# Performance work log

Measured on AMD Instinct MI355X. Metric: run time of the kernel, lower is better.

Reference implementation:

```python
import math
import jax, jax.numpy as jnp
from jax import lax
import numpy as np

D_MODEL = 1024
BATCH = 16
SEQ = 256
DEPTH = 2
DEC_BATCH = 2
DEC_SEQ = 1024
PAST_LEN = 512

GRID_W = 64
HEAD_DIM = 64
MIX_A = D_MODEL // 2
MIX_B = D_MODEL // 4
MIX_C = D_MODEL - MIX_A - MIX_B
N_HEADS_A = MIX_A // (2 * HEAD_DIM)
KEY_DIM_B = HEAD_DIM
VAL_DIM_B = HEAD_DIM
N_HEADS_B = MIX_B // VAL_DIM_B
N_HEADS_C = MIX_C // HEAD_DIM
N_KV_C = N_HEADS_C // 2
GQA_GROUP = N_HEADS_C // N_KV_C
D_FF = 4 * D_MODEL
Q_BLOCK = 128
CHUNK = 64
ROPE_THETA = 10000.0
ROPE_AXIS_PAIRS = HEAD_DIM // 4
ALPHA = (2 * DEPTH) ** 0.25
BETA = (8 * DEPTH) ** -0.25
LN_EPS = 1e-6
RMS_EPS = 1e-6
F_MIN = 1e-6
PROJ_SIZES = (MIX_A, MIX_A, MIX_A,
              N_HEADS_B * KEY_DIM_B, N_HEADS_B * KEY_DIM_B,
              N_HEADS_B * KEY_DIM_B,
              N_HEADS_B * VAL_DIM_B, N_HEADS_B * VAL_DIM_B,
              MIX_C, N_KV_C * HEAD_DIM, N_KV_C * HEAD_DIM)
N_IN = sum(PROJ_SIZES)


def _layernorm(x, g, b):
    xf = x.astype(jnp.float32)
    mu = jnp.mean(xf, axis=-1, keepdims=True)
    var = jnp.mean(jnp.square(xf - mu), axis=-1, keepdims=True)
    return ((xf - mu) * lax.rsqrt(var + LN_EPS)).astype(x.dtype) * g + b


def _rmsnorm(x, g):
    xf = x.astype(jnp.float32)
    y = xf * lax.rsqrt(jnp.mean(jnp.square(xf), axis=-1, keepdims=True) + RMS_EPS)
    return y.astype(x.dtype) * g


def _axial_rope_tables(n_tokens):
    rows = n_tokens // GRID_W
    row = jnp.repeat(jnp.arange(rows, dtype=jnp.float32), GRID_W)
    col = (jnp.arange(rows * GRID_W) % GRID_W).astype(jnp.float32)
    inv = ROPE_THETA ** (-jnp.arange(ROPE_AXIS_PAIRS, dtype=jnp.float32) / ROPE_AXIS_PAIRS)
    ang = jnp.concatenate([row[:, None] * inv, col[:, None] * inv], axis=-1)
    return jnp.cos(ang), jnp.sin(ang)


def _apply_rope(x, cos, sin):
    shp = x.shape
    bshape = (1, cos.shape[0]) + (1,) * (x.ndim - 3) + (cos.shape[1],)
    c, s = cos.reshape(bshape), sin.reshape(bshape)
    xf = x.astype(jnp.float32).reshape(shp[:-1] + (HEAD_DIM // 2, 2))
    x1, x2 = xf[..., 0], xf[..., 1]
    out = jnp.stack([x1 * c - x2 * s, x1 * s + x2 * c], axis=-1)
    return out.reshape(shp).astype(x.dtype)


def _query_block_sweep(fn, q):
    B, T = q.shape[:2]
    nb = T // Q_BLOCK
    qb = jnp.moveaxis(q.reshape((B, nb, Q_BLOCK) + q.shape[2:]), 1, 0)
    out = jnp.moveaxis(lax.map(fn, qb), 0, 1)
    return out.reshape((B, T) + out.shape[3:])


def _diff_attn_block(qb, k, v, lam):
    s = jnp.einsum('bqhmd,bkhmd->bhmqk', qb, k).astype(jnp.float32) * HEAD_DIM ** -0.5
    p = jax.nn.softmax(s, axis=-1)
    w = p[:, :, 0] - lam * p[:, :, 1]
    return jnp.einsum('bhqk,bkhe->bqhe', w.astype(v.dtype), v)


def _gqa_block(qb, k, v):
    s = jnp.einsum('bqngd,bknd->bngqk', qb, k).astype(jnp.float32) * HEAD_DIM ** -0.5
    p = jax.nn.softmax(s, axis=-1).astype(v.dtype)
    return jnp.einsum('bngqk,bknd->bqngd', p, v)


def _log_forget(x, lb):
    lb = lb.astype(jnp.float32)
    f = lb + (1.0 - lb) * jax.nn.sigmoid(x.astype(jnp.float32))
    return jnp.log(jnp.maximum(f, F_MIN))


def _hgrn2_scan(q, k, v, g, s0):
    B, T, H, DK = q.shape
    DV = v.shape[-1]
    nc = T // CHUNK

    def chunks(a):
        a = a.astype(jnp.float32).reshape((B, nc, CHUNK) + a.shape[2:])
        return jnp.moveaxis(a, 1, 0)

    causal = jnp.tril(jnp.ones((CHUNK, CHUNK), dtype=bool))[None, :, :, None, None]

    def step(S, xs):
        qc, kc, vc, gc = xs
        b = jnp.cumsum(gc, axis=1)
        o_inter = jnp.einsum('bthk,bhkv->bthv', qc * jnp.exp(b), S)
        diff = b[:, :, None] - b[:, None, :]
        decay = jnp.where(causal, jnp.exp(jnp.where(causal, diff, 0.0)), 0.0)
        attn = jnp.einsum('bthk,bshk,btshk->bths', qc, kc, decay)
        o_intra = jnp.einsum('bths,bshv->bthv', attn, vc)
        b_end = b[:, -1]
        S = jnp.exp(b_end)[..., None] * S + jnp.einsum(
            'bshk,bshv->bhkv', kc * jnp.exp(b_end[:, None] - b), vc)
        return S, o_inter + o_intra

    s_fin, o = lax.scan(step, s0.astype(jnp.float32), (chunks(q), chunks(k), chunks(v), chunks(g)))
    return jnp.moveaxis(o, 0, 1).reshape(B, T, H, DV), s_fin


def _token_mixer(h, lp, li, rope, ctx):
    B, T, _ = h.shape
    z = h @ lp['w_in']
    qa, ka, va, qb, fb_f, fb_b, ib, gb, qc, kc, vc = jnp.split(
        z, np.cumsum(PROJ_SIZES)[:-1].tolist(), axis=-1)
    qa = qa.reshape(B, T, N_HEADS_A, 2, HEAD_DIM)
    ka = ka.reshape(B, T, N_HEADS_A, 2, HEAD_DIM)
    va = va.reshape(B, T, N_HEADS_A, 2 * HEAD_DIM)
    qc = _rmsnorm(qc.reshape(B, T, N_HEADS_C, HEAD_DIM), lp['qnorm_g'])
    kc = _rmsnorm(kc.reshape(B, T, N_KV_C, HEAD_DIM), lp['knorm_g'])
    vc = vc.reshape(B, T, N_KV_C, HEAD_DIM)
    if ctx is None:
        ka_all, va_all, kc_all, vc_all = ka, va, kc, vc
        s0_f = s0_b = jnp.zeros((B, N_HEADS_B, KEY_DIM_B, VAL_DIM_B), jnp.float32)
    else:
        cos, sin = rope
        qa = _apply_rope(qa, cos, sin)
        qc = _apply_rope(qc, cos, sin)
        ka_all = jnp.concatenate([_apply_rope(ka, cos, sin), ctx[0]], axis=1)
        va_all = jnp.concatenate([va, ctx[1]], axis=1)
        kc_all = jnp.concatenate([_apply_rope(kc, cos, sin), ctx[2]], axis=1)
        vc_all = jnp.concatenate([vc, ctx[3]], axis=1)
        s0_f, s0_b = ctx[4], ctx[5]

    lam_init = 0.8 - 0.6 * math.exp(-0.3 * li)
    lam = (jnp.exp(jnp.sum(lp['lam_q1'].astype(jnp.float32) * lp['lam_k1'].astype(jnp.float32)))
           - jnp.exp(jnp.sum(lp['lam_q2'].astype(jnp.float32) * lp['lam_k2'].astype(jnp.float32)))
           + lam_init)
    oa = _query_block_sweep(lambda q: _diff_attn_block(q, ka_all, va_all, lam), qa)
    oa = _rmsnorm(oa, lp['subln_g']) * (1.0 - lam_init)

    g_f = _log_forget(fb_f, lp['lb_fwd']).reshape(B, T, N_HEADS_B, KEY_DIM_B)
    g_b = _log_forget(fb_b, lp['lb_bwd']).reshape(B, T, N_HEADS_B, KEY_DIM_B)
    qb = jax.nn.silu(qb).reshape(B, T, N_HEADS_B, KEY_DIM_B)
    vb = ib.reshape(B, T, N_HEADS_B, VAL_DIM_B)
    flip = lambda a: jnp.flip(a, axis=1)
    o_f, s_f = _hgrn2_scan(qb, -jnp.expm1(g_f), vb, g_f, s0_f)
    o_b, s_b = _hgrn2_scan(flip(qb), -jnp.expm1(flip(g_b)), flip(vb), flip(g_b), s0_b)
    ob = (o_f + flip(o_b)).astype(h.dtype)
    ob = _rmsnorm(ob, lp['gnorm_g']) * jax.nn.silu(gb.reshape(B, T, N_HEADS_B, VAL_DIM_B))

    oc = _query_block_sweep(lambda q: _gqa_block(q, kc_all, vc_all),
                            qc.reshape(B, T, N_KV_C, GQA_GROUP, HEAD_DIM))

    mixed = jnp.concatenate([oa.reshape(B, T, MIX_A), ob.reshape(B, T, MIX_B),
                             oc.reshape(B, T, MIX_C)], axis=-1)
    own = (ka, va, kc, vc, s_f.astype(h.dtype), s_b.astype(h.dtype))
    return mixed @ lp['w_out'], own


def _layer(x, mod, lp, li, rope, ctx):
    sh1, sc1, g1, sh2, sc2, g2 = jnp.split(mod, 6, axis=-1)
    m, own = _token_mixer(x * (1.0 + sc1) + sh1, lp, li, rope, ctx)
    x = _layernorm(ALPHA * x + g1 * m, lp['ln1_g'], lp['ln1_b'])
    hid = jnp.square(jax.nn.relu((x * (1.0 + sc2) + sh2) @ lp['w_ff1']))
    x = _layernorm(ALPHA * x + g2 * (hid @ lp['w_ff2']), lp['ln2_g'], lp['ln2_b'])
    return x, own


def setup_inputs(seed: int = 0) -> dict:
    key = jax.random.key(seed)
    ks = jax.random.split(key, 32)
    f32 = jnp.float32
    nrm = lambda k, shape, s=1.0: s * jax.random.normal(k, shape, f32)
    return {
        'x_prompt': nrm(ks[0], (BATCH, SEQ, D_MODEL)),
        'x_sample': nrm(ks[1], (DEC_BATCH, DEC_SEQ, D_MODEL)),
        'cache_a_k': nrm(ks[2], (DEC_BATCH, DEPTH, PAST_LEN, N_HEADS_A, 2, HEAD_DIM)),
        'cache_a_v': nrm(ks[3], (DEC_BATCH, DEPTH, PAST_LEN, N_HEADS_A, 2 * HEAD_DIM)),
        'cache_c_k': nrm(ks[4], (DEC_BATCH, DEPTH, PAST_LEN, N_KV_C, HEAD_DIM)),
        'cache_c_v': nrm(ks[5], (DEC_BATCH, DEPTH, PAST_LEN, N_KV_C, HEAD_DIM)),
        'state_b_fwd': nrm(ks[6], (DEC_BATCH, DEPTH, N_HEADS_B, KEY_DIM_B, VAL_DIM_B)),
        'state_b_bwd': nrm(ks[7], (DEC_BATCH, DEPTH, N_HEADS_B, KEY_DIM_B, VAL_DIM_B)),
        'c': nrm(ks[8], (DEC_BATCH, D_MODEL)),
        'c_ctx': nrm(ks[9], (D_MODEL,)),
        'w_ada': nrm(ks[10], (DEPTH, D_MODEL, 6 * D_MODEL), 0.5 * D_MODEL ** -0.5),
        'b_ada': nrm(ks[11], (DEPTH, 6 * D_MODEL), 0.02),
        'w_in': nrm(ks[12], (DEPTH, D_MODEL, N_IN), D_MODEL ** -0.5),
        'w_out': nrm(ks[13], (DEPTH, MIX_A + MIX_B + MIX_C, D_MODEL), BETA * (MIX_A + MIX_B + MIX_C) ** -0.5),
        'lam_q1': nrm(ks[14], (DEPTH, HEAD_DIM), 0.1),
        'lam_k1': nrm(ks[15], (DEPTH, HEAD_DIM), 0.1),
        'lam_q2': nrm(ks[16], (DEPTH, HEAD_DIM), 0.1),
        'lam_k2': nrm(ks[17], (DEPTH, HEAD_DIM), 0.1),
        'subln_g': 1.0 + nrm(ks[18], (DEPTH, 2 * HEAD_DIM), 0.02),
        'lb_logits_fwd': nrm(ks[19], (DEPTH, N_HEADS_B * KEY_DIM_B), 0.5),
        'lb_logits_bwd': nrm(ks[20], (DEPTH, N_HEADS_B * KEY_DIM_B), 0.5),
        'gnorm_g': 1.0 + nrm(ks[21], (DEPTH, VAL_DIM_B), 0.02),
        'qnorm_g': 1.0 + nrm(ks[22], (DEPTH, HEAD_DIM), 0.02),
        'knorm_g': 1.0 + nrm(ks[23], (DEPTH, HEAD_DIM), 0.02),
        'ln1_g': 1.0 + nrm(ks[24], (DEPTH, D_MODEL), 0.02),
        'ln1_b': nrm(ks[25], (DEPTH, D_MODEL), 0.02),
        'ln2_g': 1.0 + nrm(ks[26], (DEPTH, D_MODEL), 0.02),
        'ln2_b': nrm(ks[27], (DEPTH, D_MODEL), 0.02),
        'w_ff1': nrm(ks[28], (DEPTH, D_MODEL, D_FF), D_MODEL ** -0.5),
        'w_ff2': nrm(ks[29], (DEPTH, D_FF, D_MODEL), BETA * D_FF ** -0.5),
    }


def reference(x_prompt, x_sample, cache_a_k, cache_a_v, cache_c_k, cache_c_v, state_b_fwd,
              state_b_bwd, c, c_ctx, w_ada, b_ada, w_in, w_out, lam_q1, lam_k1, lam_q2, lam_k2,
              subln_g, lb_logits_fwd, lb_logits_bwd, gnorm_g, qnorm_g, knorm_g, ln1_g, ln1_b,
              ln2_g, ln2_b, w_ff1, w_ff2):
    sm_f = jax.nn.softmax(lb_logits_fwd.astype(jnp.float32), axis=0)
    sm_b = jax.nn.softmax(lb_logits_bwd.astype(jnp.float32), axis=0)
# ... rest of the reference not shown
```

## Files before the change

### kernel.hip

```cpp
#include <hip/hip_runtime.h>
#include <hip/hip_cooperative_groups.h>
#include <stdint.h>
#include <stdio.h>
namespace cg = cooperative_groups;

#ifndef MULTI_LAUNCH
#define MULTI_LAUNCH 0
#endif

#define DI __device__ __forceinline__
typedef unsigned short u16;
using bf16x8 = __attribute__((ext_vector_type(8))) short;
using f32x4 = __attribute__((ext_vector_type(4))) float;
typedef __bf16 bf2_t __attribute__((ext_vector_type(2)));
typedef float f2_t __attribute__((ext_vector_type(2)));

constexpr int D = 1024, NTOK = 6144, NCTX = 4096, NIN = 3328, DFF = 4096;
constexpr float ALPHA = 1.41421356237309515f;
constexpr float LOG2E = 1.44269504088896341f;
constexpr int LDS_BYTES = 75776;
constexpr int NPHASE = 18;

constexpr size_t O_WTIN = 0;
constexpr size_t O_WTOUT = O_WTIN + (size_t)2 * NIN * D * 2;
constexpr size_t O_WTFF1 = O_WTOUT + (size_t)2 * D * D * 2;
constexpr size_t O_WTFF2 = O_WTFF1 + (size_t)2 * DFF * D * 2;
constexpr size_t O_MODS = O_WTFF2 + (size_t)2 * D * DFF * 2;
constexpr size_t O_ROPE = O_MODS + (size_t)2 * 3 * 6144 * 4;
constexpr size_t O_QA = O_ROPE + (size_t)1024 * 32 * 2 * 4;
constexpr size_t O_KACTX = O_QA + (size_t)NTOK * 512 * 2;
constexpr size_t O_KALAT = O_KACTX + (size_t)NCTX * 512 * 2;
constexpr size_t O_VTACTX = O_KALAT + (size_t)2 * 2 * 1536 * 512 * 2;
constexpr size_t O_VTALAT = O_VTACTX + (size_t)16 * 4 * 128 * 256 * 2;
constexpr size_t O_QC = O_VTALAT + (size_t)2 * 2 * 4 * 128 * 1536 * 2;
constexpr size_t O_KCCTX = O_QC + (size_t)NTOK * 256 * 2;
constexpr size_t O_KCLAT = O_KCCTX + (size_t)NCTX * 128 * 2;
constexpr size_t O_VTCCTX = O_KCLAT + (size_t)2 * 2 * 1536 * 128 * 2;
constexpr size_t O_VTCLAT = O_VTCCTX + (size_t)16 * 2 * 64 * 256 * 2;
constexpr size_t O_KV = O_VTCLAT + (size_t)2 * 2 * 2 * 64 * 1536 * 2;
constexpr size_t O_DEC = O_KV + (size_t)768 * 4096 * 4;
constexpr size_t O_MIXED = O_DEC + (size_t)768 * 64 * 4;
constexpr size_t O_XPRE1 = O_MIXED + (size_t)NTOK * 1024 * 2;
constexpr size_t O_ST1 = O_XPRE1 + (size_t)NTOK * 1024 * 4;
constexpr size_t O_XPRE2 = O_ST1 + (size_t)NTOK * 32 * 4;
constexpr size_t O_ST2 = O_XPRE2 + (size_t)NTOK * 1024 * 4;
constexpr size_t O_ABF = O_ST2 + (size_t)NTOK * 32 * 4;
constexpr size_t O_HQ = O_ABF + (size_t)NTOK * 1024 * 2;
constexpr size_t O_HGF = O_HQ + (size_t)NTOK * 256 * 4;
constexpr size_t O_HGB = O_HGF + (size_t)NTOK * 256 * 4;
constexpr size_t O_HI = O_HGB + (size_t)NTOK * 256 * 4;
constexpr size_t O_HSG = O_HI + (size_t)NTOK * 256 * 4;
constexpr size_t O_OI = O_HSG + (size_t)NTOK * 256 * 4;
constexpr size_t O_QE = O_OI + (size_t)2 * NTOK * 256 * 4;
constexpr size_t O_END1 = O_QE + (size_t)2 * NTOK * 256 * 4;
constexpr size_t O_HID = O_HQ;
constexpr size_t O_END2 = O_HID + (size_t)NTOK * 4096 * 2;
static_assert(O_END2 <= O_END1, "HID alias must fit");
static_assert(O_END1 <= (size_t)256 * 1024 * 1024, "workspace too big");

constexpr size_t OUT_YP = 0, OUT_YS = 4194304, OUT_AK = 6291456, OUT_AV = 10485760, OUT_CK = 14680064,
                 OUT_CV = 15728640, OUT_SF = 16777216, OUT_SB = 17301504;

struct P {
  const float* in[30];
  float* out;
  char* ws;
};

DI unsigned pack2(float a, float b) {
  f2_t v = {a, b};
  bf2_t r = __builtin_convertvector(v, bf2_t);
  return __builtin_bit_cast(unsigned, r);
}
DI u16 f2bf(float x) { return (u16)(pack2(x, 0.f) & 0xffffu); }
DI float ex2(float x) { return __builtin_amdgcn_exp2f(x); }
DI float siluf(float x) { return x / (1.f + expf(-x)); }
DI float shx(float v, int m) { return __shfl_xor(v, m, 64); }
DI float red16(float x) {
  x += __builtin_bit_cast(float, __builtin_amdgcn_update_dpp(0, __builtin_bit_cast(int, x), 0xB1, 0xF, 0xF, true));
  x += __builtin_bit_cast(float, __builtin_amdgcn_update_dpp(0, __builtin_bit_cast(int, x), 0x4E, 0xF, 0xF, true));
  x += __builtin_bit_cast(float, __builtin_amdgcn_update_dpp(0, __builtin_bit_cast(int, x), 0x141, 0xF, 0xF, true));
  x += __builtin_bit_cast(float, __builtin_amdgcn_update_dpp(0, __builtin_bit_cast(int, x), 0x140, 0xF, 0xF, true));
  return x;
}
DI float xor1(float x) { return __builtin_bit_cast(float, __builtin_amdgcn_update_dpp(0, __builtin_bit_cast(int, x), 0xB1, 0xF, 0xF, true)); }
DI int ltid() { int t = threadIdx.x; asm volatile("" : "+v"(t)); return t; }
#define MFMA16(a, b, c) __builtin_amdgcn_mfma_f32_16x16x32_bf16((a), (b), (c), 0, 0, 0)

DI void p0_mod(const P& p, int item, char* smem) {
  float* ssilu = (float*)smem;
  float* red = ssilu + 3072;
  const int tid = ltid();
  __syncthreads();
  for (int i = tid; i < 3072; i += 256) {
    int w = i >> 10, k = i & 1023;
    float v = (w == 0) ? p.in[9][k] : p.in[8][(w - 1) * 1024 + k];
    ssilu[i] = siluf(v);
  }
  __syncthreads();
  const int li = item / 96, j0 = (item % 96) * 64;
  const int c4 = tid & 15, kp = tid >> 4;
  const float* W = p.in[10] + (size_t)li * 1024 * 6144 + j0 + c4 * 4;
  float4 a0 = {0, 0, 0, 0}, a1 = a0, a2 = a0;
#pragma unroll 4
  for (int kk = 0; kk < 64; ++kk) {
    int k = kp * 64 + kk;
    float4 w4 = *(const float4*)(W + (size_t)k * 6144);
    float s0 = ssilu[k], s1 = ssilu[1024 + k], s2 = ssilu[2048 + k];
    a0.x += s0 * w4.x; a0.y += s0 * w4.y; a0.z += s0 * w4.z; a0.w += s0 * w4.w;
    a1.x += s1 * w4.x; a1.y += s1 * w4.y; a1.z += s1 * w4.z; a1.w += s1 * w4.w;
    a2.x += s2 * w4.x; a2.y += s2 * w4.y; a2.z += s2 * w4.z; a2.w += s2 * w4.w;
  }
  *(float4*)(red + (kp * 3 + 0) * 64 + c4 * 4) = a0;
  *(float4*)(red + (kp * 3 + 1) * 64 + c4 * 4) = a1;
  *(float4*)(red + (kp * 3 + 2) * 64 + c4 * 4) = a2;
  __syncthreads();
  if (tid < 192) {
    int w = tid >> 6, c = tid & 63;
    float s = p.in[11][li * 6144 + j0 + c];
    for (int q = 0; q < 16; ++q) s += red[(q * 3 + w) * 64 + c];
    ((float*)(p.ws + O_MODS))[(li * 3 + w) * 6144 + j0 + c] = s;
  }
}

DI void p0_rope(const P& p, int item) {
  float* R = (float*)(p.ws + O_ROPE);
  for (int i = ltid(); i < 4096; i += 256) {
    int idx = item * 4096 + i;
    int t = idx >> 5, pp = idx & 31;
    float inv = powf(10000.f, -(float)(pp & 15) / 16.f);
    float pos = (pp < 16) ? (float)(t >> 6) : (float)(t & 63);
    float ang = pos * inv;
    R[idx * 2] = cosf(ang);
    R[idx * 2 + 1] = sinf(ang);
  }
}

DI void p0_copyk(const P& p, int item, bool isA) {
  const int W = isA ? 512 : 128;
  const float* src = isA ? p.in[2] : p.in[4];
  u16* dst = (u16*)(p.ws + (isA ? O_KALAT : O_KCLAT));
  for (int i = 0; i < 4; ++i) {
    size_t e = (size_t)item * 4096 + (size_t)(ltid() + 256 * i) * 4;
    float4 v = *(const float4*)(src + e);
    int c = (int)(e % W);
    size_t r = e / W;
    int pp = (int)(r % 512);
    int bl = (int)(r / 512);
    int b = bl >> 1, li = bl & 1;
    uint2 o;
    o.x = pack2(v.x, v.y);
    o.y = pack2(v.z, v.w);
    *(uint2*)(dst + ((size_t)((li * 2 + b) * 1536 + 1024 + pp)) * W + c) = o;
  }
}

DI void transpose_tile(const float* src, int sstride, u16* dst, int dstride, char* smem) {
  float* t = (float*)smem;
  const int tid = ltid();
  __syncthreads();
#pragma unroll
  for (int i = 0; i < 4; ++i) {
    int idx = tid + 256 * i;
    int r = idx >> 4, c4 = idx & 15;
    float4 v = *(const float4*)(src + (size_t)r * sstride + c4 * 4);
    float* q = t + r * 65 + c4 * 4;
    q[0] = v.x; q[1] = v.y; q[2] = v.z; q[3] = v.w;
  }
  __syncthreads();
  const int c = tid >> 2, rs = tid & 3;
  unsigned o[8];
#pragma unroll
  for (int e = 0; e < 8; ++e) {
    float a = t[(rs * 16 + 2 * e) * 65 + c], b = t[(rs * 16 + 2 * e + 1) * 65 + c];
    o[e] = pack2(a, b);
  }
  uint4* dp = (uint4*)(dst + (size_t)c * dstride + rs * 16);
  dp[0] = make_uint4(o[0], o[1], o[2], o[3]);
  dp[1] = make_uint4(o[4], o[5], o[6], o[7]);
}

DI void phase0(const P& p, char* smem) {
  constexpr int N_MOD = 192, N_ROPE = 8, N_AK = 256, N_CK = 64;
  constexpr int T_IN = 1664, T_OUT = 512, T_FF1 = 2048, T_FF2 = 2048, T_AV = 256, T_CV = 64;
  constexpr int B_ROPE = N_MOD, B_AK = B_ROPE + N_ROPE, B_CK = B_AK + N_AK, B_T = B_CK + N_CK;
  constexpr int TOTAL = B_T + T_IN + T_OUT + T_FF1 + T_FF2 + T_AV + T_CV;
  for (int it = blockIdx.x; it < TOTAL; it += gridDim.x) {
    if (it < B_ROPE) p0_mod(p, it, smem);
    else if (it < B_AK) p0_rope(p, it - B_ROPE);
    else if (it < B_CK) p0_copyk(p, it - B_AK, true);
    else if (it < B_T) p0_copyk(p, it - B_CK, false);
    else {
      int t = it - B_T;
      if (t < T_IN) {
        int li = t / 832, r = t % 832, kt = r / 52, nt = r % 52;
        transpose_tile(p.in[12] + (size_t)li * 1024 * NIN + (size_t)(kt * 64) * NIN + nt * 64, NIN,
                       (u16*)(p.ws + O_WTIN) + (size_t)li * NIN * 1024 + (size_t)(nt * 64) * 1024 + kt * 64, 1024, smem);
      } else if ((t -= T_IN) < T_OUT) {
        int li = t / 256, r = t % 256, kt = r / 16, nt = r % 16;
        transpose_tile(p.in[13] + (size_t)li * 1024 * 1024 + (size_t)(kt * 64) * 1024 + nt * 64, 1024,
                       (u16*)(p.ws + O_WTOUT) + (size_t)li * 1024 * 1024 + (size_t)(nt * 64) * 1024 + kt * 64, 1024, smem);
      } else if ((t -= T_OUT) < T_FF1) {
        int li = t / 1024, r = t % 1024, kt = r / 64, nt = r % 64;
        transpose_tile(p.in[28] + (size_t)li * 1024 * DFF + (size_t)(kt * 64) * DFF + nt * 64, DFF,
                       (u16*)(p.ws + O_WTFF1) + (size_t)li * DFF * 1024 + (size_t)(nt * 64) * 1024 + kt * 64, 1024, smem);
      } else if ((t -= T_FF1) < T_FF2) {
        int li = t / 1024, r = t % 1024, kt = r / 16, nt = r % 16;
        transpose_tile(p.in[29] + (size_t)li * DFF * 1024 + (size_t)(kt * 64) * 1024 + nt * 64, 1024,
                       (u16*)(p.ws + O_WTFF2) + (size_t)li * 1024 * DFF + (size_t)(nt * 64) * DFF + kt * 64, DFF, smem);
      } else if ((t -= T_FF2) < T_AV) {
        int bl = t / 64, r = t % 64, pt = r / 8, ct = r % 8;
        int b = bl >> 1, li = bl & 1;
        transpose_tile(p.in[3] + ((size_t)bl * 512 + pt * 64) * 512 + ct * 64, 512,
                       (u16*)(p.ws + O_VTALAT) + ((size_t)(li * 2 + b) * 512 + ct * 64) * 1536 + 1024 + pt * 64, 1536, smem);
      } else {
        t -= T_AV;
        int bl = t / 16, r = t % 16, pt = r / 2, ct = r % 2;
        int b = bl >> 1, li = bl & 1;
        transpose_tile(p.in[5] + ((size_t)bl * 512 + pt * 64) * 128 + ct * 64, 128,
                       (u16*)(p.ws + O_VTCLAT) + ((size_t)(li * 2 + b) * 128 + ct * 64) * 1536 + 1024 + pt * 64, 1536, smem);
      }
    }
  }
}

struct GA {
  const float* alo;
  const float* ahi;
  const float* stats;
  const float* lng;
  const float* lnb;
  const float* mods;
  int sc_off, sh_off;
  const u16* a16;
  const u16* bt;
  int K, N;
  float* xout;
  float* sout;
  u16* hid;
};

DI void epi_inproj(const P& p, int li, f32x4 (&acc)[4][4], int R0, int C0);

typedef unsigned u32x4 __attribute__((ext_vector_type(4)));
typedef unsigned u32x2 __attribute__((ext_vector_type(2)));

template <int EPI>
DI void gemm_tile(const P& p, const GA& g, int li, int m0, int n0, char* smem) {
  const int tid = ltid(), lane = tid & 63, wid = tid >> 6, wr = wid >> 1, wc = wid & 1;
  const int l16 = lane & 15, q4 = lane >> 4;
  u16* sA0 = (u16*)smem;
  u16* sB0 = sA0 + 128 * 72;
  u16* sA1 = sB0 + 128 * 72;
  u16* sB1 = sA1 + 128 * 72;
  float2* sStat = (float2*)(smem + 73728);
  const int K = g.K;
  const int rtype = (m0 < NCTX) ? 0 : 1 + ((m0 - NCTX) >> 10);
  const float* modv = g.mods + rtype * 6144;
  const float* fsrc = (m0 < NCTX) ? g.alo + (size_t)m0 * 1024 : g.ahi + (size_t)(m0 - NCTX) * 1024;

  __syncthreads();
  if constexpr (EPI == 1) {
    if (g.stats != nullptr && tid < 128) {
      const float4* sp = (const float4*)(g.stats + (size_t)(m0 + tid) * 32);
      float s1 = 0.f, s2 = 0.f;
#pragma unroll
      for (int i = 0; i < 8; ++i) {
        float4 v = sp[i];
        s1 += v.x + v.z;
        s2 += v.y + v.w;
      }
      float mu = s1 * (1.f / 1024.f);
      float var = s2 * (1.f / 1024.f) - mu * mu;
      sStat[tid] = make_float2(mu, rsqrtf(fmaxf(var, 0.f) + 1e-6f));
    }
  }

  f32x4 acc[4][4];
#pragma unroll
  for (int i = 0; i < 4; ++i)
#pragma unroll
    for (int j = 0; j < 4; ++j) acc[i][j] = f32x4{0.f, 0.f, 0.f, 0.f};

  u32x4 ra0[4], rb0[4], ra1[4], rb1[4];
  const unsigned goff = (unsigned)(tid >> 3) * (unsigned)K + (unsigned)(tid & 7) * 8u;
  const unsigned loff = (unsigned)(tid >> 3) * 72u + (unsigned)(tid & 7) * 8u;
  const u16* abase = g.a16 + (size_t)m0 * K;
  const u16* bbase = g.bt + (size_t)n0 * K;
#define GLOAD(RA, RB, KT)                                                        \
  _Pragma("unroll") for (int i = 0; i < 4; ++i) {                                \
    RA[i] = *(const u32x4*)(abase + (size_t)(32 * i) * K + (KT) * 64 + goff);    \
    RB[i] = *(const u32x4*)(bbase + (size_t)(32 * i) * K + (KT) * 64 + goff);    \
  }
#define LSTORE(SA, SB, RA, RB)                                                   \
  _Pragma("unroll") for (int i = 0; i < 4; ++i) {                                \
    *(u32x4*)(SA + 32 * i * 72 + loff) = RA[i];                                  \
    *(u32x4*)(SB + 32 * i * 72 + loff) = RB[i];                                  \
  }
#define COMPUTE(SA, SB)                                                          \
  _Pragma("unroll") for (int s = 0; s < 2; ++s) {                                \
    bf16x8 af[4], bfr[4];                                                        \
    _Pragma("unroll") for (int i = 0; i < 4; ++i) {                              \
      af[i] = *(const bf16x8*)(SA + (wr * 64 + i * 16 + l16) * 72 + s * 32 + q4 * 8);  \
      bfr[i] = *(const bf16x8*)(SB + (wc * 64 + i * 16 + l16) * 72 + s * 32 + q4 * 8); \
    }                                                                            \
    _Pragma("unroll") for (int i = 0; i < 4; ++i)                                \
      _Pragma("unroll") for (int j = 0; j < 4; ++j) acc[i][j] = MFMA16(af[i], bfr[j], acc[i][j]); \
    __builtin_amdgcn_sched_barrier(0);                                           \
  }

  const int nk = K >> 6;
#define SB0 __builtin_amdgcn_sched_barrier(0)
  GLOAD(ra0, rb0, 0);
  SB0;
  GLOAD(ra1, rb1, 1);
  SB0;
  LSTORE(sA0, sB0, ra0, rb0);
  SB0;
  GLOAD(ra0, rb0, 2);
  SB0;
  __syncthreads();
#pragma unroll 1
  for (int kt = 0; kt < nk - 4; kt += 2) {
    SB0;
    LSTORE(sA1, sB1, ra1, rb1);
    SB0;
    GLOAD(ra1, rb1, kt + 3);
    SB0;
// ... 212 lines not shown
    else if (type == T_KA) {
      W = 512;
      if (!lat) { dst = (u16*)(p.ws + O_KACTX); rowbase = (size_t)R0 * 512; }
      else { dst = (u16*)(p.ws + O_KALAT); rowbase = ((size_t)(li * 2 + b) * 1536 + tb) * 512; }
    } else {
      W = 128;
      if (!lat) { dst = (u16*)(p.ws + O_KCCTX); rowbase = (size_t)R0 * 128; }
      else { dst = (u16*)(p.ws + O_KCLAT); rowbase = ((size_t)(li * 2 + b) * 1536 + tb) * 128; }
    }
#pragma unroll
    for (int i = 0; i < 4; ++i)
#pragma unroll
      for (int r = 0; r < 4; ++r) {
        size_t base = rowbase + (size_t)(i * 16 + q4 * 4 + r) * W + cbase;
#pragma unroll
        for (int j = 0; j < 4; ++j) dst[base + j * 16 + l16] = f2bf(acc[i][j][r]);
      }
  } else if (type == T_VA || type == T_VC) {
    u16* dst;
    int L;
    size_t hb;
    if (type == T_VA) {
      int h = cbase >> 7, dv0 = cbase & 127;
      if (!lat) { dst = (u16*)(p.ws + O_VTACTX); L = 256; hb = ((size_t)(b * 4 + h) * 128 + dv0) * 256; }
      else { dst = (u16*)(p.ws + O_VTALAT); L = 1536; hb = ((size_t)((li * 2 + b) * 4 + h) * 128 + dv0) * 1536; }
    } else {
      int n = cbase >> 6;
      if (!lat) { dst = (u16*)(p.ws + O_VTCCTX); L = 256; hb = ((size_t)(b * 2 + n) * 64) * 256; }
      else { dst = (u16*)(p.ws + O_VTCLAT); L = 1536; hb = ((size_t)((li * 2 + b) * 2 + n) * 64) * 1536; }
    }
#pragma unroll
    for (int i = 0; i < 4; ++i)
#pragma unroll
      for (int j = 0; j < 4; ++j) {
        uint2 o;
        o.x = pack2(acc[i][j][0], acc[i][j][1]);
        o.y = pack2(acc[i][j][2], acc[i][j][3]);
        *(uint2*)(dst + hb + (size_t)(j * 16 + l16) * L + tb + i * 16 + q4 * 4) = o;
      }
  } else {
    float* dst;
    if (type == T_QB) dst = (float*)(p.ws + O_HQ);
    else if (type == T_FF) dst = (float*)(p.ws + O_HGF);
    else if (type == T_FB) dst = (float*)(p.ws + O_HGB);
    else if (type == T_IB) dst = (float*)(p.ws + O_HI);
    else dst = (float*)(p.ws + O_HSG);
    float lbv[4] = {0.f, 0.f, 0.f, 0.f};
    if ((type == T_FF || type == T_FB) && li == 1) {
      const float* lg = (type == T_FF) ? p.in[19] : p.in[20];
#pragma unroll
      for (int j = 0; j < 4; ++j) {
        int c = cbase + j * 16 + l16;
        lbv[j] = 1.f / (1.f + expf(lg[c] - lg[256 + c]));
      }
    }
#pragma unroll
    for (int i = 0; i < 4; ++i)
#pragma unroll
      for (int r = 0; r < 4; ++r) {
        size_t base = (size_t)(R0 + i * 16 + q4 * 4 + r) * 256 + cbase;
#pragma unroll
        for (int j = 0; j < 4; ++j) {
          float v = acc[i][j][r];
          float o;
          if (type == T_QB || type == T_GB) o = v * __frcp_rn(1.f + __expf(-v));
          else if (type == T_IB) o = v;
          else {
            float sg = __frcp_rn(1.f + __expf(-v));
            float f = lbv[j] + (1.f - lbv[j]) * sg;
            o = __logf(fmaxf(f, 1e-6f));
          }
          dst[base + j * 16 + l16] = o;
        }
      }
  }
}

template <int EPI>
DI void gemm_phase(const P& p, const GA& g, int li, char* smem) {
  const int NT = g.N >> 7;
  const int xcd = blockIdx.x & 7, lb = blockIdx.x >> 3, nlb = gridDim.x >> 3;
  if (lb >= nlb) return;
  for (int t = lb; t < 6 * NT; t += nlb) {
    int mt = xcd * 6 + t / NT, nt = t % NT;
    gemm_tile<EPI>(p, g, li, mt * 128, nt * 128, smem);
  }
}


template <int KW, int DV>
DI void attn_gload(const u16* Kb, int kstride, const u16* VT, int L, int kb, int tid, u32x4 (&kr)[KW / 32], u32x4 (&vr)[DV / 32]) {
  constexpr int KPR = 256 / (KW / 8);
  const unsigned koff = (unsigned)(tid / (KW / 8)) * (unsigned)kstride + (unsigned)(tid % (KW / 8)) * 8u;
  const unsigned voff = (unsigned)(tid >> 3) * (unsigned)L + (unsigned)(tid & 7) * 8u;
#pragma unroll
  for (int i = 0; i < KW / 32; ++i) {
    const u16* kbp = Kb + (size_t)(kb * 64 + KPR * i) * kstride;
    kr[i] = *(const u32x4*)(kbp + koff);
  }
#pragma unroll
  for (int i = 0; i < DV / 32; ++i) {
    const u16* vbp = VT + (size_t)(32 * i) * L + kb * 64;
    vr[i] = *(const u32x4*)(vbp + voff);
  }
}
template <int KW, int DV>
DI void attn_lstore(u16* sK, u16* sV, int tid, const u32x4 (&kr)[KW / 32], const u32x4 (&vr)[DV / 32]) {
  constexpr int KS = KW + 8;
#pragma unroll
  for (int i = 0; i < KW / 32; ++i) {
    int idx = tid + 256 * i;
    int key = idx / (KW / 8), cc = idx % (KW / 8);
    *(u32x4*)(sK + key * KS + cc * 8) = kr[i];
  }
#pragma unroll
  for (int i = 0; i < DV / 32; ++i) {
    int idx = tid + 256 * i;
    int row = idx >> 3, cc = idx & 7;
    *(u32x4*)(sV + row * 72 + cc * 8) = vr[i];
  }
}

template <int KW, int DV>
DI void attn_compute(const u16* sK, const u16* sV, int kfo, int l16, int q4, const bf16x8& qf0, const bf16x8& qf1,
                     f32x4 (&o)[DV / 16], float& m, float& l) {
  constexpr int KS = KW + 8, NDT = DV / 16;
  const float c = 0.125f * LOG2E;
  f32x4 st[4];
#pragma unroll
  for (int kt = 0; kt < 4; ++kt) {
    const u16* kp = sK + (kt * 16 + l16) * KS + kfo + q4 * 8;
    bf16x8 k0 = *(const bf16x8*)kp;
    bf16x8 k1 = *(const bf16x8*)(kp + 32);
    f32x4 z = {0.f, 0.f, 0.f, 0.f};
    z = MFMA16(k0, qf0, z);
    st[kt] = MFMA16(k1, qf1, z);
  }
  float bm = st[0][0];
#pragma unroll
  for (int kt = 0; kt < 4; ++kt)
#pragma unroll
    for (int r = 0; r < 4; ++r) bm = fmaxf(bm, st[kt][r]);
  bm = fmaxf(bm, shx(bm, 16));
  bm = fmaxf(bm, shx(bm, 32));
  const float mn = fmaxf(m, bm);
  const float alpha = ex2((m - mn) * c);
  m = mn;
  float ps = 0.f;
#pragma unroll
  for (int kt = 0; kt < 4; ++kt)
#pragma unroll
    for (int r = 0; r < 4; ++r) {
      float pv = ex2((st[kt][r] - mn) * c);
      st[kt][r] = pv;
      ps += pv;
    }
  l = l * alpha + ps;
#pragma unroll
  for (int d = 0; d < NDT; ++d) {
    o[d][0] *= alpha; o[d][1] *= alpha; o[d][2] *= alpha; o[d][3] *= alpha;
  }
#pragma unroll
  for (int ks = 0; ks < 2; ++ks) {
    u32x4 pu;
    pu.x = pack2(st[2 * ks][0], st[2 * ks][1]);
    pu.y = pack2(st[2 * ks][2], st[2 * ks][3]);
    pu.z = pack2(st[2 * ks + 1][0], st[2 * ks + 1][1]);
// ... 485 lines not shown
      s2 = __shfl(s2, 0, 64);
      mu = s1 * (1.f / 1024.f);
      rs = rsqrtf(fmaxf(s2 * (1.f / 1024.f) - mu * mu, 0.f) + 1e-6f);
    }
    const float* x = row < NCTX ? lo + (size_t)row * 1024 : hi + (size_t)(row - NCTX) * 1024;
    const int rtype = row < NCTX ? 0 : 1 + ((row - NCTX) >> 10);
    const float* mv = mods + rtype * 6144;
#pragma unroll
    for (int i = 0; i < 4; ++i) {
      const int c = (lane + 64 * i) * 4;
      f32x4 v = *(const f32x4*)(x + c);
      f32x4 sc = *(const f32x4*)(mv + sc_off + c) + 1.f;
      f32x4 sh = *(const f32x4*)(mv + sh_off + c);
      if (stats != nullptr) {
        f32x4 gg = *(const f32x4*)(lng + c);
        f32x4 bb = *(const f32x4*)(lnb + c);
        v = (v - mu) * rs * gg + bb;
      }
      v = v * sc + sh;
      u32x2 o;
      o.x = pack2(v.x, v.y);
      o.y = pack2(v.z, v.w);
      *(u32x2*)(dst + (size_t)row * 1024 + c) = o;
    }
  }
}

DI void final_ln(const P& p) {
  const int lane = ltid() & 63, wid = ltid() >> 6;
  const float* X = (const float*)(p.ws + O_XPRE2);
  const float* ST = (const float*)(p.ws + O_ST2);
  const float* g = p.in[26] + 1024;
  const float* bb = p.in[27] + 1024;
  for (int it = blockIdx.x; it < NTOK / 4; it += gridDim.x) {
    int row = it * 4 + wid;
    float s1 = 0.f, s2 = 0.f;
    if (lane < 16) {
      float2 v = *(const float2*)(ST + (size_t)row * 32 + lane * 2);
      s1 = v.x;
      s2 = v.y;
    }
#pragma unroll
    for (int s = 1; s < 16; s <<= 1) { s1 += shx(s1, s); s2 += shx(s2, s); }
    s1 = __shfl(s1, 0, 64);
    s2 = __shfl(s2, 0, 64);
    float mu = s1 * (1.f / 1024.f);
    float rs = rsqrtf(fmaxf(s2 * (1.f / 1024.f) - mu * mu, 0.f) + 1e-6f);
    float* out = p.out + (row < NCTX ? OUT_YP + (size_t)row * 1024 : OUT_YS + (size_t)(row - NCTX) * 1024);
#pragma unroll
    for (int i = 0; i < 4; ++i) {
      int c = (lane + 64 * i) * 4;
      float4 x = *(const float4*)(X + (size_t)row * 1024 + c);
      float4 gg = *(const float4*)(g + c);
      float4 b4 = *(const float4*)(bb + c);
      *(float4*)(out + c) = make_float4((x.x - mu) * rs * gg.x + b4.x, (x.y - mu) * rs * gg.y + b4.y,
                                         (x.z - mu) * rs * gg.z + b4.z, (x.w - mu) * rs * gg.w + b4.w);
    }
  }
}

DI void run_phase(const P& p, int ph, char* smem, int sub = 0) {
  if (ph == 0) { phase0(p, smem); return; }
  if (ph == NPHASE - 1) { final_ln(p); return; }
  const int li = (ph - 1) >> 3, s = (ph - 1) & 7;
  float* XPRE1 = (float*)(p.ws + O_XPRE1);
  float* XPRE2 = (float*)(p.ws + O_XPRE2);
  float* ST1 = (float*)(p.ws + O_ST1);
  float* ST2 = (float*)(p.ws + O_ST2);
  GA g;
  g.mods = (const float*)(p.ws + O_MODS) + li * 3 * 6144;
  g.a16 = (const u16*)(p.ws + O_ABF); g.xout = nullptr; g.sout = nullptr; g.hid = nullptr;
  g.alo = nullptr; g.ahi = nullptr; g.stats = nullptr; g.lng = nullptr; g.lnb = nullptr; g.sc_off = 0; g.sh_off = 0;
  const float* xin_lo = li == 0 ? p.in[0] : XPRE2;
  const float* xin_hi = li == 0 ? p.in[1] : XPRE2 + (size_t)NCTX * 1024;
  const float* xin_st = li == 0 ? nullptr : ST2;
  const float* xin_g = p.in[26] + (li == 0 ? 0 : (li - 1) * 1024);
  const float* xin_b = p.in[27] + (li == 0 ? 0 : (li - 1) * 1024);
  if (s == 0) {
    ln_apply(p, xin_lo, xin_hi, xin_st, xin_g, xin_b, g.mods, 1024, 0);
  } else if (s == 1) {
    g.bt = (const u16*)(p.ws + O_WTIN) + (size_t)li * NIN * D; g.K = D; g.N = NIN;
    gemm_phase<0>(p, g, li, smem);
  } else if (s == 2) {
    const int it_lo = sub == 2 ? 256 : (sub == 3 ? 1024 : 0), it_hi = sub == 1 ? 256 : (sub == 2 ? 1024 : 1536);
    for (int it = it_lo + blockIdx.x; it < it_hi; it += gridDim.x) {
      if (it >= 256 && it < 1024) h1_item(p, it - 256, smem);
      else attnA_item(p, li, it < 256 ? it : it - 768, smem);
    }
  } else if (s == 3) {
    for (int it = blockIdx.x; it < 384 + 384; it += gridDim.x) {
      if (it >= 128 && it < 512) h2_item(p, li, it - 128, smem);
      else attnC_item(p, li, it < 128 ? it : it - 384, smem);
    }
  } else if (s == 4) {
    g.alo = xin_lo; g.ahi = xin_hi; g.stats = xin_st; g.lng = xin_g; g.lnb = xin_b;
    g.sc_off = 2048;
    g.a16 = (const u16*)(p.ws + O_MIXED);
    g.bt = (const u16*)(p.ws + O_WTOUT) + (size_t)li * D * D; g.K = D; g.N = D;
    g.xout = XPRE1; g.sout = ST1;
    gemm_phase<1>(p, g, li, smem);
  } else if (s == 5) {
    ln_apply(p, XPRE1, XPRE1 + (size_t)NCTX * 1024, ST1, p.in[24] + li * 1024, p.in[25] + li * 1024, g.mods, 4096, 3072);
  } else if (s == 6) {
    g.bt = (const u16*)(p.ws + O_WTFF1) + (size_t)li * DFF * D; g.K = D; g.N = DFF;
    g.hid = (u16*)(p.ws + O_HID);
    gemm_phase<2>(p, g, li, smem);
  } else {
    g.alo = XPRE1; g.ahi = XPRE1 + (size_t)NCTX * 1024; g.stats = ST1; g.lng = p.in[24] + li * 1024; g.lnb = p.in[25] + li * 1024;
    g.sc_off = 5120;
    g.a16 = (const u16*)(p.ws + O_HID);
    g.bt = (const u16*)(p.ws + O_WTFF2) + (size_t)li * D * DFF; g.K = DFF; g.N = D;
    g.xout = XPRE2; g.sout = ST2;
    gemm_phase<1>(p, g, li, smem);
  }
}

#define XB_TMO      128
#define XB_XCNT(j)  (256  + 64 * (j))
#define XB_XSUB(j)  (1280 + 64 * (j))
#define XB_XGEN(j)  (2304 + 64 * (j))
#define XB_TOP      3328
#define XB_TOPGEN   3392
#define XCD_BAR_WORDS 3456
#define XB_SPIN_CAP (1u << 20)
#define LAS __attribute__((address_space(3)))
DI unsigned xb_ld(unsigned* p) { return __hip_atomic_load(p, __ATOMIC_RELAXED, __HIP_MEMORY_SCOPE_AGENT); }
DI unsigned xb_add(unsigned* p, unsigned v) { return __hip_atomic_fetch_add(p, v, __ATOMIC_RELAXED, __HIP_MEMORY_SCOPE_AGENT); }
DI unsigned xb_xcc_id() { return (unsigned)__builtin_amdgcn_s_getreg((3 << 11) | 20) & 0xFu; }
#define XB_SPIN(cond, bar) do { unsigned _sp = 0; while (cond) { __builtin_amdgcn_s_sleep(1); \
    if ((++_sp & 255u) == 0u) { if (xb_ld(&(bar)[XB_TMO])) break; if (_sp > XB_SPIN_CAP) { atomicAdd(&(bar)[XB_TMO], 1u); break; } } } } while (0)
struct XcdBarrier { unsigned* bar; unsigned x; volatile LAS unsigned* st; };
DI XcdBarrier xcd_barrier_post(unsigned* bar, volatile LAS unsigned* st) {
  XcdBarrier b; b.bar = bar; b.x = xb_xcc_id(); b.st = st;
  if (threadIdx.x == 0) (void)xb_add(&bar[XB_XCNT(b.x)], 1u);
  return b;
}
DI void xcd_barrier_complete(unsigned* bar, unsigned x, unsigned& nloc, unsigned& nx) {
  const unsigned G = gridDim.x * gridDim.y * gridDim.z;
  unsigned sum, cnt, mine, sp = 0u;
  for (;;) {
    sum = 0u; cnt = 0u; mine = 0u;
#pragma unroll
    for (unsigned j = 0; j < 16; ++j) { const unsigned c = xb_ld(&bar[XB_XCNT(j)]); sum += c; cnt += (c > 0u) ? 1u : 0u; mine = (j == x) ? c : mine; }
    if (sum == G) break;
    __builtin_amdgcn_s_sleep(1);
    if ((++sp & 255u) == 0u) { if (xb_ld(&bar[XB_TMO])) break; if (sp > XB_SPIN_CAP) { atomicAdd(&bar[XB_TMO], 1u); break; } }
  }
  nloc = mine > 0u ? mine : 1u; nx = cnt > 0u ? cnt : 1u;
}
DI void xcd_barrier(const XcdBarrier& b) {
  asm volatile("s_waitcnt vmcnt(0)" ::: "memory");
  __syncthreads();
  if (threadIdx.x == 0) {
    unsigned* bar = b.bar;
    __builtin_amdgcn_s_waitcnt(0);
    unsigned nloc = b.st[0], nx = b.st[1];
    if (nloc == 0u) { xcd_barrier_complete(bar, b.x, nloc, nx); b.st[0] = nloc; b.st[1] = nx; }
    const unsigned old = xb_add(&bar[XB_XSUB(b.x)], 1u);
    const unsigned gen = old / nloc;
    if (old + 1u == (gen + 1u) * nloc) {
      __builtin_amdgcn_fence(__ATOMIC_RELEASE, "agent");
      asm volatile("s_waitcnt vmcnt(0)" ::: "memory");
      const unsigned og = xb_add(&bar[XB_TOP], 1u);
      const unsigned tg = og / nx;
      if (og + 1u == (tg + 1u) * nx) xb_add(&bar[XB_TOPGEN], 1u);
      else XB_SPIN(xb_ld(&bar[XB_TOPGEN]) == tg, bar);
      __builtin_amdgcn_fence(__ATOMIC_ACQUIRE, "agent");
      xb_add(&bar[XB_XGEN(b.x)], 1u);
      asm volatile("s_waitcnt vmcnt(0)" ::: "memory");
    } else {
      XB_SPIN(xb_ld(&bar[XB_XGEN(b.x)]) == gen, bar);
      __builtin_amdgcn_fence(__ATOMIC_ACQUIRE, "agent");
      asm volatile("s_waitcnt vmcnt(0)" ::: "memory");
    }
  }
// ... 74 lines not shown
```

Before: 977.9 us.

## Software-pipeline weight transposes, reorder GEMM tiles, rebalance attention/HGRN phases

```diff
diff --git a/kernel.hip b/kernel.hip
--- a/kernel.hip
+++ b/kernel.hip
@@ -14,6 +14,8 @@
 using f32x4 = __attribute__((ext_vector_type(4))) float;
 typedef __bf16 bf2_t __attribute__((ext_vector_type(2)));
 typedef float f2_t __attribute__((ext_vector_type(2)));
+typedef unsigned u32x4 __attribute__((ext_vector_type(4)));
+typedef unsigned u32x2 __attribute__((ext_vector_type(2)));
 
 constexpr int D = 1024, NTOK = 6144, NCTX = 4096, NIN = 3328, DFF = 4096;
 constexpr float ALPHA = 1.41421356237309515f;
@@ -102,7 +104,7 @@
   const int c4 = tid & 15, kp = tid >> 4;
   const float* W = p.in[10] + (size_t)li * 1024 * 6144 + j0 + c4 * 4;
   float4 a0 = {0, 0, 0, 0}, a1 = a0, a2 = a0;
-#pragma unroll 4
+#pragma unroll 16
   for (int kk = 0; kk < 64; ++kk) {
     int k = kp * 64 + kk;
     float4 w4 = *(const float4*)(W + (size_t)k * 6144);
@@ -155,72 +157,92 @@
   }
 }
 
-DI void transpose_tile(const float* src, int sstride, u16* dst, int dstride, char* smem) {
-  float* t = (float*)smem;
-  const int tid = ltid();
-  __syncthreads();
-#pragma unroll
-  for (int i = 0; i < 4; ++i) {
-    int idx = tid + 256 * i;
-    int r = idx >> 4, c4 = idx & 15;
-    float4 v = *(const float4*)(src + (size_t)r * sstride + c4 * 4);
-    float* q = t + r * 65 + c4 * 4;
-    q[0] = v.x; q[1] = v.y; q[2] = v.z; q[3] = v.w;
-  }
-  __syncthreads();
-  const int c = tid >> 2, rs = tid & 3;
-  unsigned o[8];
-#pragma unroll
-  for (int e = 0; e < 8; ++e) {
-    float a = t[(rs * 16 + 2 * e) * 65 + c], b = t[(rs * 16 + 2 * e + 1) * 65 + c];
-    o[e] = pack2(a, b);
-  }
-  uint4* dp = (uint4*)(dst + (size_t)c * dstride + rs * 16);
-  dp[0] = make_uint4(o[0], o[1], o[2], o[3]);
-  dp[1] = make_uint4(o[4], o[5], o[6], o[7]);
+struct TDesc { const float* src; int sstride; u16* dst; int dstride; };
+
+DI TDesc tdesc(const P& p, int t) {
+  constexpr int T_IN = 1664, T_OUT = 512, T_FF1 = 2048, T_FF2 = 2048, T_AV = 256;
+  TDesc d;
+  if (t < T_IN) {
+    int li = t / 832, r = t % 832, kt = r / 52, nt = r % 52;
+    d.src = p.in[12] + (size_t)li * 1024 * NIN + (size_t)(kt * 64) * NIN + nt * 64; d.sstride = NIN;
+    d.dst = (u16*)(p.ws + O_WTIN) + (size_t)li * NIN * 1024 + (size_t)(nt * 64) * 1024 + kt * 64; d.dstride = 1024;
+  } else if ((t -= T_IN) < T_OUT) {
+    int li = t / 256, r = t % 256, kt = r / 16, nt = r % 16;
+    d.src = p.in[13] + (size_t)li * 1024 * 1024 + (size_t)(kt * 64) * 1024 + nt * 64; d.sstride = 1024;
+    d.dst = (u16*)(p.ws + O_WTOUT) + (size_t)li * 1024 * 1024 + (size_t)(nt * 64) * 1024 + kt * 64; d.dstride = 1024;
+  } else if ((t -= T_OUT) < T_FF1) {
+    int li = t / 1024, r = t % 1024, kt = r / 64, nt = r % 64;
+    d.src = p.in[28] + (size_t)li * 1024 * DFF + (size_t)(kt * 64) * DFF + nt * 64; d.sstride = DFF;
+    d.dst = (u16*)(p.ws + O_WTFF1) + (size_t)li * DFF * 1024 + (size_t)(nt * 64) * 1024 + kt * 64; d.dstride = 1024;
+  } else if ((t -= T_FF1) < T_FF2) {
+    int li = t / 1024, r = t % 1024, kt = r / 16, nt = r % 16;
+    d.src = p.in[29] + (size_t)li * DFF * 1024 + (size_t)(kt * 64) * 1024 + nt * 64; d.sstride = 1024;
+    d.dst = (u16*)(p.ws + O_WTFF2) + (size_t)li * 1024 * DFF + (size_t)(nt * 64) * DFF + kt * 64; d.dstride = DFF;
+  } else if ((t -= T_FF2) < T_AV) {
+    int bl = t / 64, r = t % 64, pt = r / 8, ct = r % 8;
+    int b = bl >> 1, li = bl & 1;
+    d.src = p.in[3] + ((size_t)bl * 512 + pt * 64) * 512 + ct * 64; d.sstride = 512;
+    d.dst = (u16*)(p.ws + O_VTALAT) + ((size_t)(li * 2 + b) * 512 + ct * 64) * 1536 + 1024 + pt * 64; d.dstride = 1536;
+  } else {
+    t -= T_AV;
+    int bl = t / 16, r = t % 16, pt = r / 2, ct = r % 2;
+    int b = bl >> 1, li = bl & 1;
+    d.src = p.in[5] + ((size_t)bl * 512 + pt * 64) * 128 + ct * 64; d.sstride = 128;
+    d.dst = (u16*)(p.ws + O_VTCLAT) + ((size_t)(li * 2 + b) * 128 + ct * 64) * 1536 + 1024 + pt * 64; d.dstride = 1536;
+  }
+  return d;
 }
 
 DI void phase0(const P& p, char* smem) {
   constexpr int N_MOD = 192, N_ROPE = 8, N_AK = 256, N_CK = 64;
-  constexpr int T_IN = 1664, T_OUT = 512, T_FF1 = 2048, T_FF2 = 2048, T_AV = 256, T_CV = 64;
   constexpr int B_ROPE = N_MOD, B_AK = B_ROPE + N_ROPE, B_CK = B_AK + N_AK, B_T = B_CK + N_CK;
-  constexpr int TOTAL = B_T + T_IN + T_OUT + T_FF1 + T_FF2 + T_AV + T_CV;
-  for (int it = blockIdx.x; it < TOTAL; it += gridDim.x) {
+  constexpr int NTILES = 1664 + 512 + 2048 + 2048 + 256 + 64;
+  for (int it = blockIdx.x; it < B_T; it += gridDim.x) {
     if (it < B_ROPE) p0_mod(p, it, smem);
     else if (it < B_AK) p0_rope(p, it - B_ROPE);
     else if (it < B_CK) p0_copyk(p, it - B_AK, true);
-    else if (it < B_T) p0_copyk(p, it - B_CK, false);
-    else {
-      int t = it - B_T;
-      if (t < T_IN) {
-        int li = t / 832, r = t % 832, kt = r / 52, nt = r % 52;
-        transpose_tile(p.in[12] + (size_t)li * 1024 * NIN + (size_t)(kt * 64) * NIN + nt * 64, NIN,
-                       (u16*)(p.ws + O_WTIN) + (size_t)li * NIN * 1024 + (size_t)(nt * 64) * 1024 + kt * 64, 1024, smem);
-      } else if ((t -= T_IN) < T_OUT) {
-        int li = t / 256, r = t % 256, kt = r / 16, nt = r % 16;
-        transpose_tile(p.in[13] + (size_t)li * 1024 * 1024 + (size_t)(kt * 64) * 1024 + nt * 64, 1024,
-                       (u16*)(p.ws + O_WTOUT) + (size_t)li * 1024 * 1024 + (size_t)(nt * 64) * 1024 + kt * 64, 1024, smem);
-      } else if ((t -= T_OUT) < T_FF1) {
-        int li = t / 1024, r = t % 1024, kt = r / 64, nt = r % 64;
-        transpose_tile(p.in[28] + (size_t)li * 1024 * DFF + (size_t)(kt * 64) * DFF + nt * 64, DFF,
-                       (u16*)(p.ws + O_WTFF1) + (size_t)li * DFF * 1024 + (size_t)(nt * 64) * 1024 + kt * 64, 1024, smem);
-      } else if ((t -= T_FF1) < T_FF2) {
-        int li = t / 1024, r = t % 1024, kt = r / 16, nt = r % 16;
-        transpose_tile(p.in[29] + (size_t)li * DFF * 1024 + (size_t)(kt * 64) * 1024 + nt * 64, 1024,
-                       (u16*)(p.ws + O_WTFF2) + (size_t)li * 1024 * DFF + (size_t)(nt * 64) * DFF + kt * 64, DFF, smem);
-      } else if ((t -= T_FF2) < T_AV) {
-        int bl = t / 64, r = t % 64, pt = r / 8, ct = r % 8;
-        int b = bl >> 1, li = bl & 1;
-        transpose_tile(p.in[3] + ((size_t)bl * 512 + pt * 64) * 512 + ct * 64, 512,
-                       (u16*)(p.ws + O_VTALAT) + ((size_t)(li * 2 + b) * 512 + ct * 64) * 1536 + 1024 + pt * 64, 1536, smem);
-      } else {
-        t -= T_AV;
-        int bl = t / 16, r = t % 16, pt = r / 2, ct = r % 2;
-        int b = bl >> 1, li = bl & 1;
-        transpose_tile(p.in[5] + ((size_t)bl * 512 + pt * 64) * 128 + ct * 64, 128,
-                       (u16*)(p.ws + O_VTCLAT) + ((size_t)(li * 2 + b) * 128 + ct * 64) * 1536 + 1024 + pt * 64, 1536, smem);
-      }
-    }
+    else p0_copyk(p, it - B_CK, false);
+  }
+  float* tl = (float*)smem;
+  const int tid = ltid();
+  const int lr = tid >> 4, lc4 = tid & 15;
+  const int c = tid >> 2, rs = tid & 3;
+  int t = blockIdx.x;
+  f32x4 v[4];
+  TDesc cur;
+  if (t < NTILES) {
+    cur = tdesc(p, t);
+#pragma unroll
+    for (int i = 0; i < 4; ++i) v[i] = *(const f32x4*)(cur.src + (size_t)(lr + 16 * i) * cur.sstride + lc4 * 4);
+  }
+  while (t < NTILES) {
+    __syncthreads();
+#pragma unroll
+    for (int i = 0; i < 4; ++i) {
+      float* q = tl + (lr + 16 * i) * 65 + lc4 * 4;
+      q[0] = v[i].x; q[1] = v[i].y; q[2] = v[i].z; q[3] = v[i].w;
+    }
+    const int tn = t + gridDim.x;
+    TDesc nxt = cur;
+    if (tn < NTILES) {
+      nxt = tdesc(p, tn);
+#pragma unroll
+      for (int i = 0; i < 4; ++i) v[i] = *(const f32x4*)(nxt.src + (size_t)(lr + 16 * i) * nxt.sstride + lc4 * 4);
+    }
+    __syncthreads();
+    u32x4 o0, o1;
+    {
+      const float* q = tl + (rs * 16) * 65 + c;
+      o0.x = pack2(q[0 * 65], q[1 * 65]);   o0.y = pack2(q[2 * 65], q[3 * 65]);
+      o0.z = pack2(q[4 * 65], q[5 * 65]);   o0.w = pack2(q[6 * 65], q[7 * 65]);
+      o1.x = pack2(q[8 * 65], q[9 * 65]);   o1.y = pack2(q[10 * 65], q[11 * 65]);
+      o1.z = pack2(q[12 * 65], q[13 * 65]); o1.w = pack2(q[14 * 65], q[15 * 65]);
+    }
+    u32x4* dp = (u32x4*)(cur.dst + (size_t)c * cur.dstride + rs * 16);
+    dp[0] = o0;
+    dp[1] = o1;
+    cur = nxt;
+    t = tn;
   }
 }
 
@@ -242,8 +264,6 @@
 
 DI void epi_inproj(const P& p, int li, f32x4 (&acc)[4][4], int R0, int C0);
 
-typedef unsigned u32x4 __attribute__((ext_vector_type(4)));
-typedef unsigned u32x2 __attribute__((ext_vector_type(2)));
 
 template <int EPI>
 DI void gemm_tile(const P& p, const GA& g, int li, int m0, int n0, char* smem) {
@@ -622,7 +642,7 @@
   const int xcd = blockIdx.x & 7, lb = blockIdx.x >> 3, nlb = gridDim.x >> 3;
   if (lb >= nlb) return;
   for (int t = lb; t < 6 * NT; t += nlb) {
-    int mt = xcd * 6 + t / NT, nt = t % NT;
+    int mt = xcd * 6 + t % 6, nt = t / 6;
     gemm_tile<EPI>(p, g, li, mt * 128, nt * 128, smem);
   }
 }
@@ -1274,15 +1294,15 @@
     g.bt = (const u16*)(p.ws + O_WTIN) + (size_t)li * NIN * D; g.K = D; g.N = NIN;
     gemm_phase<0>(p, g, li, smem);
   } else if (s == 2) {
-    const int it_lo = sub == 2 ? 256 : (sub == 3 ? 1024 : 0), it_hi = sub == 1 ? 256 : (sub == 2 ? 1024 : 1536);
-    for (int it = it_lo + blockIdx.x; it < it_hi; it += gridDim.x) {
-      if (it >= 256 && it < 1024) h1_item(p, it - 256, smem);
-      else attnA_item(p, li, it < 256 ? it : it - 768, smem);
+    for (int it = blockIdx.x; it < 1664; it += gridDim.x) {
+      if (it >= 384 && it < 1152) h1_item(p, it - 384, smem);
+      else if (it >= 256 && it < 384) attnC_item(p, li, it - 256, smem);
+      else attnA_item(p, li, it < 256 ? it : it - 896, smem);
     }
   } else if (s == 3) {
-    for (int it = blockIdx.x; it < 384 + 384; it += gridDim.x) {
-      if (it >= 128 && it < 512) h2_item(p, li, it - 128, smem);
-      else attnC_item(p, li, it < 128 ? it : it - 384, smem);
+    for (int it = blockIdx.x; it < 640; it += gridDim.x) {
+      if (it < 384) h2_item(p, li, it, smem);
+      else attnC_item(p, li, it - 384 + 128, smem);
     }
   } else if (s == 4) {
     g.alo = xin_lo; g.ahi = xin_hi; g.stats = xin_st; g.lng = xin_g; g.lnb = xin_b;
```

New measurement: 965.9 us. No clear change (-1.2%).
